# Kernel optimization log

Measured on AMD Instinct MI355X. Metric: run time of the kernel, lower is better.

Reference implementation:

```python
"""Two post-norm (DeepNorm) hybrid decoder layers with parallel head groups.

Each layer: one combined input projection of the residual stream is partitioned
among two head groups that read the same input: a gated DeltaNet linear-attention
group (short causal conv on q/k/v, per-head decay, chunked delta rule, gated
RMSNorm) and a MoBA block-sparse softmax attention group (partial rotary, top-3
fully-past blocks chosen by q . mean(k), plus the causal own block, attended by
gathering the chosen blocks' keys/values). Group outputs are concatenated and
mapped by one output projection; x <- LN(alpha*x + mix). A gated MLP with a causal
depthwise convolution (width 3) between up-projection and activation follows;
x <- LN(alpha*x + ffn).

Inputs: x (BATCH, SEQ, D_MODEL) float32; per-layer parameters stacked on a
leading DEPTH axis. Output: (BATCH, SEQ, D_MODEL).
"""
import jax, jax.numpy as jnp
from jax import lax
import numpy as np

D_MODEL = 1024
BATCH = 8
SEQ = 4096
DEPTH = 2

GDN_HEADS = D_MODEL // 256
GDN_DK = 128
GDN_DV = 128
GDN_CONV = 4
GDN_CHUNK = 64
MOBA_HEADS = D_MODEL // 128
MOBA_DH = 64
MOBA_BLOCK = 256
MOBA_TOPK = 3
MOBA_QCHUNK = 32
ROPE_DIMS = MOBA_DH // 4
ROPE_THETA = 500000.0
GDN_QK_W = GDN_HEADS * GDN_DK
GDN_V_W = GDN_HEADS * GDN_DV
MOBA_W = MOBA_HEADS * MOBA_DH
D_MIX = GDN_V_W + MOBA_W
IN_SPLITS = (GDN_QK_W, GDN_QK_W, GDN_V_W, GDN_HEADS, GDN_HEADS, GDN_V_W, MOBA_W, MOBA_W, MOBA_W)
N_IN = sum(IN_SPLITS)
D_FF = 256 * ((8 * D_MODEL // 3 + 255) // 256)
FFN_CONV = 3
DEEPNORM_ALPHA = (2 * DEPTH) ** 0.25
DEEPNORM_BETA = (8 * DEPTH) ** -0.25
LN_EPS = 1e-5
NORM_EPS = 1e-6


def layer_norm(x, g, b):
    xf = x.astype(jnp.float32)
    mu = xf.mean(-1, keepdims=True)
    var = jnp.square(xf - mu).mean(-1, keepdims=True)
    return ((xf - mu) * lax.rsqrt(var + LN_EPS) * g + b).astype(x.dtype)


def causal_dwconv(x, w):
    k_w = w.shape[0]
    s = x.shape[1]
    xp = jnp.pad(x, ((0, 0), (k_w - 1, 0), (0, 0)))
    return sum(xp[:, j:j + s, :] * w[j] for j in range(k_w))


def l2norm(x):
    return x * lax.rsqrt(jnp.sum(x * x, -1, keepdims=True) + NORM_EPS)


def split_heads(t, n_heads):
    b, s, _ = t.shape
    return t.reshape(b, s, n_heads, -1).transpose(0, 2, 1, 3)


def partial_rotary(x, pos):
    half = ROPE_DIMS // 2
    inv = ROPE_THETA ** (-jnp.arange(half, dtype=jnp.float32) / half)
    ang = pos.astype(jnp.float32)[:, None] * inv[None, :]
    cos = jnp.cos(ang).astype(x.dtype)
    sin = jnp.sin(ang).astype(x.dtype)
    x1, x2, rest = x[..., :half], x[..., half:ROPE_DIMS], x[..., ROPE_DIMS:]
    return jnp.concatenate([x1 * cos - x2 * sin, x2 * cos + x1 * sin, rest], -1)


def gated_delta_rule(q, k, v, g, beta):
    '''Chunked gated delta rule (float32).
    S_t = exp(g_t) (I - beta_t k_t k_t^T) S_{t-1} + beta_t k_t v_t^T ;  o_t = S_t^T q_t
    q,k: [B,H,S,DK]  v: [B,H,S,DV]  g (log decay), beta: [B,H,S]  -> o: [B,H,S,DV]'''
    b_, h, s, dk = q.shape
    dv = v.shape[-1]
    c = GDN_CHUNK
    n = s // c
    q = q * dk ** -0.5
    resh = lambda t: t.reshape(b_, h, n, c, *t.shape[3:])
    q, k, v, g, beta = map(resh, (q, k, v, g, beta))
    g = jnp.cumsum(g, axis=-1)
    idx = jnp.arange(c)
    lower_incl = idx[:, None] >= idx[None, :]
    decay = jnp.exp(jnp.where(lower_incl, g[..., :, None] - g[..., None, :], -jnp.inf))
    k_beta = k * beta[..., None]
    a_strict = jnp.where(idx[:, None] > idx[None, :],
                         jnp.einsum('bhncd,bhnmd->bhncm', k_beta, k) * decay, 0.0)
    t_mat = a_strict + jnp.eye(c, dtype=q.dtype)
    rhs = jnp.concatenate([v * beta[..., None], k_beta * jnp.exp(g)[..., None]], -1)
    sol = lax.linalg.triangular_solve(t_mat, rhs, left_side=True, lower=True, unit_diagonal=True)
    u, w = sol[..., :dv], sol[..., dv:]
    attn_intra = jnp.einsum('bhncd,bhnmd->bhncm', q, k) * decay
    q_dec = q * jnp.exp(g)[..., None]
    g_last = g[..., -1]
    k_dec = k * jnp.exp(g_last[..., None] - g)[..., None]

    def step(state, xs):
        q_c, k_c, u_c, w_c, a_c, gl = xs
        v_new = u_c - jnp.einsum('bhcd,bhde->bhce', w_c, state)
        o = jnp.einsum('bhcd,bhde->bhce', q_c, state) + jnp.einsum('bhcm,bhme->bhce', a_c, v_new)
        state = state * jnp.exp(gl)[..., None, None] + jnp.einsum('bhcd,bhce->bhde', k_c, v_new)
        return state, o

    xs = tuple(jnp.moveaxis(t, 2, 0) for t in (q_dec, k_dec, u, w, attn_intra, g_last))
    s0 = jnp.zeros((b_, h, dk, dv), q.dtype)
    _, o = lax.scan(step, s0, xs)
    return jnp.moveaxis(o, 0, 2).reshape(b_, h, s, dv)


def gdn_mixer(q, k, v, a_logit, b_logit, z, conv_w, a_log, dt_bias, norm_g):
    b_, s, _ = q.shape
    qkv = jax.nn.silu(causal_dwconv(jnp.concatenate([q, k, v], -1), conv_w))
    q, k, v = jnp.split(qkv, [GDN_QK_W, 2 * GDN_QK_W], -1)
    f32 = jnp.float32
    qh = l2norm(split_heads(q, GDN_HEADS).astype(f32))
    kh = l2norm(split_heads(k, GDN_HEADS).astype(f32))
    vh = split_heads(v, GDN_HEADS).astype(f32)
    beta = jax.nn.sigmoid(b_logit.astype(f32)).transpose(0, 2, 1)
    g = (-jnp.exp(a_log.astype(f32)) * jax.nn.softplus(a_logit.astype(f32) + dt_bias.astype(f32))).transpose(0, 2, 1)
    o = gated_delta_rule(qh, kh, vh, g, beta).transpose(0, 2, 1, 3)
    o = o * lax.rsqrt(jnp.mean(o * o, -1, keepdims=True) + NORM_EPS) * norm_g.astype(f32)
    o = o * jax.nn.silu(z.reshape(b_, s, GDN_HEADS, GDN_DV).astype(f32))
    return o.reshape(b_, s, GDN_V_W).astype(q.dtype)


def moba_mixer(q, k, v, pos):
    b_, s, _ = q.shape
    h, dh, blk, qc_len = MOBA_HEADS, MOBA_DH, MOBA_BLOCK, MOBA_QCHUNK
    qh = partial_rotary(split_heads(q, h), pos)
    kh = partial_rotary(split_heads(k, h), pos)
    vh = split_heads(v, h)
    nb = -(-s // blk)
    pad = nb * blk - s
    n_sel = min(MOBA_TOPK, nb)
    kb = jnp.pad(kh, ((0, 0), (0, 0), (0, pad), (0, 0))).reshape(b_, h, nb, blk, dh)
    vb = jnp.pad(vh, ((0, 0), (0, 0), (0, pad), (0, 0))).reshape(b_, h, nb, blk, dh)
    k_mean = kb.mean(axis=3)
    nq = s // qc_len
    q_chunks = jnp.moveaxis(qh.reshape(b_, h, nq, qc_len, dh), 2, 0)
    scale = dh ** -0.5
    bi = jnp.arange(b_)[:, None, None, None]
    hi = jnp.arange(h)[None, :, None, None]
    blk_ids = jnp.arange(nb)
    sel_rank = jnp.arange(n_sel)

    def attend(args):
        q_c, ci = args
        t = ci * qc_len + jnp.arange(qc_len)
        own = (ci * qc_len) // blk
        gate = jnp.einsum('bhqd,bhnd->bhqn', q_c, k_mean).astype(jnp.float32)
        gate = jnp.where(blk_ids < own, gate, -jnp.inf)
        _, sel = lax.top_k(gate, n_sel)
        sel_valid = sel_rank < own
        k_sel = kb[bi, hi, sel]
        v_sel = vb[bi, hi, sel]
        s_sel = jnp.einsum('bhqd,bhqjkd->bhqjk', q_c, k_sel).astype(jnp.float32) * scale
        s_sel = jnp.where(sel_valid[:, None], s_sel, -jnp.inf).reshape(b_, h, qc_len, n_sel * blk)
        k_own = lax.dynamic_index_in_dim(kb, own, axis=2, keepdims=False)
        v_own = lax.dynamic_index_in_dim(vb, own, axis=2, keepdims=False)
        s_own = jnp.einsum('bhqd,bhkd->bhqk', q_c, k_own).astype(jnp.float32) * scale
        key_pos = own * blk + jnp.arange(blk)
        s_own = jnp.where(key_pos[None, :] <= t[:, None], s_own, -jnp.inf)
        p = jax.nn.softmax(jnp.concatenate([s_own, s_sel], -1), axis=-1).astype(v_sel.dtype)
        p_own = p[..., :blk]
        p_sel = p[..., blk:].reshape(b_, h, qc_len, n_sel, blk)
        return (jnp.einsum('bhqk,bhkd->bhqd', p_own, v_own)
                + jnp.einsum('bhqjk,bhqjkd->bhqd', p_sel, v_sel))

    o = lax.map(attend, (q_chunks, jnp.arange(nq)))
    o = jnp.moveaxis(o, 0, 2).reshape(b_, h, s, dh)
    return o.transpose(0, 2, 1, 3).reshape(b_, s, MOBA_W)


def hybrid_layer(x, w_in, gdn_conv_w, gdn_a_log, gdn_dt_bias, gdn_norm_g, w_out,
                 ln1_g, ln1_b, w_up, ffn_conv_w, ffn_conv_b, w_down, ln2_g, ln2_b, pos):
    proj = x @ w_in
    offs = np.cumsum(IN_SPLITS)[:-1].tolist()
    q_a, k_a, v_a, a_logit, b_logit, z, q_b, k_b, v_b = jnp.split(proj, offs, -1)
    o_a = gdn_mixer(q_a, k_a, v_a, a_logit, b_logit, z, gdn_conv_w, gdn_a_log, gdn_dt_bias, gdn_norm_g)
    o_b = moba_mixer(q_b, k_b, v_b, pos)
    mix = jnp.concatenate([o_a, o_b], -1) @ w_out
    x = layer_norm(DEEPNORM_ALPHA * x + mix, ln1_g, ln1_b)
    hid = causal_dwconv(x @ w_up, ffn_conv_w) + ffn_conv_b
    gate, val = jnp.split(hid, 2, -1)
    ffn = (jax.nn.silu(gate) * val) @ w_down
    return layer_norm(DEEPNORM_ALPHA * x + ffn, ln2_g, ln2_b)


def setup_inputs(seed: int = 0) -> dict:
    key = jax.random.key(seed)
    ks = jax.random.split(key, 16)
    f = jnp.float32
    nrm = lambda k, shape, scale: jax.random.normal(k, shape, f) * scale
    x = jax.random.normal(ks[0], (BATCH, SEQ, D_MODEL), f)
    w_in = nrm(ks[1], (DEPTH, D_MODEL, N_IN), D_MODEL ** -0.5)
    gdn_conv_w = nrm(ks[2], (DEPTH, GDN_CONV, 2 * GDN_QK_W + GDN_V_W), GDN_CONV ** -0.5)
    gdn_a_log = jnp.log(jax.random.uniform(ks[3], (DEPTH, GDN_HEADS), f, 1.0, 16.0))
    dt = jnp.exp(jax.random.uniform(ks[4], (DEPTH, GDN_HEADS), f, float(np.log(1e-3)), float(np.log(1e-1))))
    gdn_dt_bias = dt + jnp.log(-jnp.expm1(-dt))
    gdn_norm_g = 1.0 + nrm(ks[5], (DEPTH, GDN_DV), 0.02)
    w_out = nrm(ks[6], (DEPTH, D_MIX, D_MODEL), DEEPNORM_BETA * D_MIX ** -0.5)
    ln1_g = 1.0 + nrm(ks[7], (DEPTH, D_MODEL), 0.02)
    ln1_b = nrm(ks[8], (DEPTH, D_MODEL), 0.02)
    w_up = nrm(ks[9], (DEPTH, D_MODEL, 2 * D_FF), D_MODEL ** -0.5)
    ffn_conv_w = nrm(ks[10], (DEPTH, FFN_CONV, 2 * D_FF), FFN_CONV ** -0.5)
    ffn_conv_b = nrm(ks[11], (DEPTH, 2 * D_FF), 0.01)
    w_down = nrm(ks[12], (DEPTH, D_FF, D_MODEL), DEEPNORM_BETA * D_FF ** -0.5)
    ln2_g = 1.0 + nrm(ks[13], (DEPTH, D_MODEL), 0.02)
    ln2_b = nrm(ks[14], (DEPTH, D_MODEL), 0.02)
    return {'x': x, 'w_in': w_in, 'gdn_conv_w': gdn_conv_w, 'gdn_a_log': gdn_a_log,
            'gdn_dt_bias': gdn_dt_bias, 'gdn_norm_g': gdn_norm_g, 'w_out': w_out,
            'ln1_g': ln1_g, 'ln1_b': ln1_b, 'w_up': w_up, 'ffn_conv_w': ffn_conv_w,
            'ffn_conv_b': ffn_conv_b, 'w_down': w_down, 'ln2_g': ln2_g, 'ln2_b': ln2_b}


def reference(x, w_in, gdn_conv_w, gdn_a_log, gdn_dt_bias, gdn_norm_g, w_out,
              ln1_g, ln1_b, w_up, ffn_conv_w, ffn_conv_b, w_down, ln2_g, ln2_b):
    pos = jnp.arange(x.shape[1], dtype=jnp.int32)
    for l in range(DEPTH):
        x = hybrid_layer(x, w_in[l], gdn_conv_w[l], gdn_a_log[l], gdn_dt_bias[l], gdn_norm_g[l],
                         w_out[l], ln1_g[l], ln1_b[l], w_up[l], ffn_conv_w[l], ffn_conv_b[l],
                         w_down[l], ln2_g[l], ln2_b[l], pos)
    return x
```

## Files before the change

### kernel.hip

```cpp
#include <hip/hip_runtime.h>
#include <hip/hip_cooperative_groups.h>
#include <hip/hip_bf16.h>
#include <cstdio>
#include <cstdint>
#include <cmath>
namespace cg = cooperative_groups;
__device__ __forceinline__ int opaque_tid() { int t = threadIdx.x; asm volatile("" : "+v"(t)); return t; }
namespace pg8 {
#define PG8_LAS __attribute__((address_space(3)))
typedef unsigned short bf16_t;
typedef short bf16x8 __attribute__((ext_vector_type(8)));
typedef float f32x4 __attribute__((ext_vector_type(4)));
typedef unsigned u32x4 __attribute__((ext_vector_type(4)));
constexpr int BM = 256, BK = 64, HALF = 128, HTB = HALF * BK * 2  , STAGE_BYTES = 8 * HTB, NXCD = 8, WGM = 8;

__host__ __device__ __forceinline__ int lds_byte(int r, int c) { const int st = (r >> 4) * 2 + (c >> 5), rr = r & 15, cc = c & 31, ob = rr * 64 + cc * 2; return st * 1024 + (ob ^ (((ob >> 9) & 1) << 5)); }
__host__ __device__ __forceinline__ void stage_rc(int b, int& R, int& C) { const int st = b / 1024, sb = b % 1024, swz = sb ^ (((sb >> 9) & 1) << 5); R = (st >> 1) * 16 + swz / 64; C = (st & 1) * 32 + (swz % 64) / 2; }
__host__ __device__ __forceinline__ int perm32(int rho) { const int n = rho >> 4, i = rho & 15; return 8 * (i >> 2) + 4 * n + (i & 3); }

struct Unit { int pm, pn; };
struct Gemm { const bf16_t* A; const bf16_t* Bt; int M, N, K; };

struct StaticOrder {
    int nM, nN, nwg, G, c;
    __host__ __device__ void init(int M, int N, int G_, int c_) { nM = M / BM; nN = N / BM; nwg = nM * nN; G = G_; c = c_; }
    __host__ __device__ bool next(int i, Unit& u) const {
        const long L = (long)i * G + c; if (L >= nwg) return false;
        int wgid = (int)L; { const int q = nwg / NXCD, r = nwg % NXCD, xcd = wgid % NXCD, off = wgid / NXCD; wgid = (xcd < r ? xcd * (q + 1) : r * (q + 1) + (xcd - r) * q) + off; }
        const int nig = WGM * nN, gid = wgid / nig, fm = gid * WGM, gsz = (nM - fm) < WGM ? (nM - fm) : WGM;
        u.pm = fm + ((wgid % nig) % gsz); u.pn = (wgid % nig) / gsz; return true;
    }
    __device__ __forceinline__ void a_ready(const Unit&) const {}
    __device__ __forceinline__ void done(const Unit&) const {}
};

__device__ __forceinline__ unsigned cvt_pk_bf16(float lo, float hi) { unsigned r; asm volatile("v_cvt_pk_bf16_f32 %0, %1, %2" : "=v"(r) : "v"(lo), "v"(hi)); return r; }
typedef float f32x2 __attribute__((ext_vector_type(2)));
typedef unsigned u32x2 __attribute__((ext_vector_type(2)));
struct EpiBf16 {
    static constexpr bool PERM = true, AFTER_DRAIN = false;
    bf16_t* O; int ldc;
    __device__ __forceinline__ void operator()(const f32x4 (&acc)[2][2][4][2], const Unit& u, int wr, int wc, int fr, int fq) const {
        const int row0 = u.pm * BM + wr * 64 + fr; const int col0 = u.pn * BM + wc * 32 + 8 * fq;
#pragma unroll
        for (int ai = 0; ai < 2; ++ai)
#pragma unroll
            for (int m = 0; m < 4; ++m) { bf16_t* rowp = O + (size_t)(row0 + ai * HALF + m * 16) * ldc + col0;
#pragma unroll
                for (int bj = 0; bj < 2; ++bj) { const f32x4 v0 = acc[ai][bj][m][0], v1 = acc[ai][bj][m][1];
                    u32x4 w; w.x = cvt_pk_bf16(v0[0], v0[1]); w.y = cvt_pk_bf16(v0[2], v0[3]); w.z = cvt_pk_bf16(v1[0], v1[1]); w.w = cvt_pk_bf16(v1[2], v1[3]);
                    *(u32x4*)(rowp + bj * HALF) = w; } }
    }
};
struct EpiResF32 {
    static constexpr bool PERM = false, AFTER_DRAIN = false;
    const float* res; float* out; int ldc; float alpha;
    __device__ __forceinline__ void operator()(const f32x4 (&acc)[2][2][4][2], const Unit& u, int wr, int wc, int fr, int fq) const {
        const int row0 = u.pm * BM + wr * 64 + fr; const int col0 = u.pn * BM + wc * 32 + 4 * fq;
#pragma unroll
// ... 531 lines not shown
        for (int i = 0; i < 8; ++i) {
            const float inv = powf(500000.0f, -(float)i / 8.0f);
            const float ang = (float)pos * inv; float sn, cs; sincosf(ang, &sn, &cs);
            const float q1 = q[i], q2 = q[i + 8], k1 = k[i], k2 = k[i + 8];
            q[i] = q1 * cs - q2 * sn; q[i + 8] = q2 * cs + q1 * sn; k[i] = k1 * cs - k2 * sn; k[i + 8] = k2 * cs + k1 * sn;
        }
    }
    const float C2 = 0.125f * 1.4426950408889634f;
#pragma unroll
    for (int v = 0; v < 4; ++v) { v4u a, c;
#pragma unroll
        for (int e = 0; e < 4; ++e) { a[e] = pk2(q[8 * v + 2 * e] * C2, q[8 * v + 2 * e + 1] * C2); c[e] = pk2(k[8 * v + 2 * e], k[8 * v + 2 * e + 1]); }
        *(v4u*)(qp + 8 * v) = a; *(v4u*)(kp + 8 * v) = c; }
#pragma unroll
    for (int i = 0; i < 32; ++i) tile[r * 65 + 32 * part + i] = k[i];
    __syncthreads();
    { const int d = tid & 63, seg = tid >> 6; float s = 0.f;
#pragma unroll 8
      for (int rr = 0; rr < 32; ++rr) s += tile[(seg * 32 + rr) * 65 + d];
      psum[seg * 64 + d] = s; }
    __syncthreads();
    if (tid < 64) { float s = 0.f;
#pragma unroll
        for (int w = 0; w < 8; ++w) s += psum[w * 64 + tid];
        kmean[((size_t)(b * 8 + h) * 16 + j) * 64 + tid] = s * (1.0f / 256.0f); }
    __syncthreads();
}

__device__ __forceinline__ void moba_select(int b, int h, int qb, const bf16* proj, const float* kmean_bh, unsigned char* lds) {
    const int tid = opaque_tid(), r = tid >> 1, half = tid & 1;
    const bf16* qp = proj + ((size_t)b * SEQL + qb * 256 + r) * NINP + C_QB + h * 64 + 32 * half;
    float q[32];
#pragma unroll
    for (int v = 0; v < 4; ++v) { const v4u a = *(const v4u*)(qp + 8 * v);
#pragma unroll
        for (int e = 0; e < 4; ++e) { q[8 * v + 2 * e] = bf2f((unsigned short)(a[e] & 0xffffu)); q[8 * v + 2 * e + 1] = bf2f((unsigned short)(a[e] >> 16)); } }
    float gate[16];
#pragma unroll
    for (int j = 0; j < 16; ++j) { float sg = -INFINITY;
        if (j < qb) { const float* km = kmean_bh + j * 64 + 32 * half; float a_ = 0.f;
#pragma unroll
            for (int v = 0; v < 8; ++v) { const f32x4 k4 = *(const f32x4*)(km + 4 * v); a_ += q[4 * v] * k4[0] + q[4 * v + 1] * k4[1] + q[4 * v + 2] * k4[2] + q[4 * v + 3] * k4[3]; }
            a_ += __shfl_xor(a_, 1); sg = a_; }
        gate[j] = sg; }
    unsigned selmask = 0u;
#pragma unroll
    for (int rk = 0; rk < 3; ++rk) { float best = -INFINITY; int bi = -1;
#pragma unroll
        for (int j = 0; j < 16; ++j) { const bool ok = (j < qb) && !((selmask >> j) & 1u) && (gate[j] > best); if (ok) { best = gate[j]; bi = j; } }
        if (bi >= 0) selmask |= (1u << bi); }
    if (half == 0) ((unsigned*)(lds + attn_body::SEL_OFF))[r] = selmask;
}
namespace gdn {
constexpr int LQN = 0, LQD = 17408, LKN = 34816, LVBT = 52224, LKBG = 70656, LKDT = 89088, LAF = 107520, LTINV = 124928, LATT = 134144, LGATE = 143360;
constexpr int SQ = 136, ST = 72, SA = 68;
__device__ __forceinline__ bf16x8 ld16(const unsigned char* p) { return *(const bf16x8*)p; }

__device__ __forceinline__ void prep_item(const bf16* proj, unsigned char* rec, float* glast_out, const float* cw, float a_log_h, float dt_bias_h, int b, int h, int n, unsigned char* lds) {
    const int tid = opaque_tid(), lane = tid & 63, wid = tid >> 6, g = lane >> 4, ln = lane & 15;
    bf16* Qn = (bf16*)(lds + LQN); bf16* Qd = (bf16*)(lds + LQD); bf16* Kn = (bf16*)(lds + LKN);
    bf16* VbT = (bf16*)(lds + LVBT); bf16* KbgT = (bf16*)(lds + LKBG); bf16* KdT = (bf16*)(lds + LKDT);
    float* Af = (float*)(lds + LAF); bf16* Wl = (bf16*)(lds + LAF); bf16* Tinv = (bf16*)(lds + LTINV); bf16* Att = (bf16*)(lds + LATT);
    float* gcum = (float*)(lds + LGATE); float* beta = gcum + 64; float* expg = gcum + 128; float* kdf = gcum + 192;
    const int t0 = n * 64; const size_t rowb = (size_t)b * SEQL;
    if (wid == 0) {
        const bf16* pr = proj + (rowb + t0 + lane) * NINP;
        const float al = bf2f(pr[C_AL + h]), bl = bf2f(pr[C_BL + h]);
        const float xx = al + dt_bias_h; const float sp = (xx > 20.f) ? xx : log1pf(expf(xx));
        float gv = -expf(a_log_h) * sp;
#pragma unroll
        for (int o = 1; o < 64; o <<= 1) { const float t = __shfl_up(gv, o); if (lane >= o) gv += t; }
        const float gl = __shfl(gv, 63);
        gcum[lane] = gv; beta[lane] = 1.0f / (1.0f + expf(-bl)); expg[lane] = expf(gv); kdf[lane] = expf(gl - gv);
        if (lane == 0) *glast_out = gl;
    }
    __syncthreads();
    {
        const int r = tid >> 3, part = tid & 7;
        const float be = beta[r], eg = expg[r], kd = kdf[r];
#pragma unroll
        for (int sec = 0; sec < 3; ++sec) {
            const int cb = sec * 512 + h * 128 + part * 16;
            float y[16];
#pragma unroll
            for (int i = 0; i < 16; ++i) y[i] = 0.f;
#pragma unroll
            for (int off = 0; off < 4; ++off) {
                const int t = t0 + r - 3 + off;
                v4u x0 = (v4u){0u, 0u, 0u, 0u}, x1 = x0;
                if (t >= 0) { const bf16* xp = proj + (rowb + t) * NINP + cb; x0 = *(const v4u*)xp; x1 = *(const v4u*)(xp + 8); }
                const float* wp = cw + off * 1536 + cb;
#pragma unroll
                for (int v = 0; v < 4; ++v) { const f32x4 w4 = *(const f32x4*)(wp + 4 * v);
                    const unsigned ua = (v < 2) ? x0[2 * v] : x1[2 * v - 4], ub = (v < 2) ? x0[2 * v + 1] : x1[2 * v - 3];
                    y[4 * v + 0] += w4[0] * bf2f((unsigned short)(ua & 0xffffu)); y[4 * v + 1] += w4[1] * bf2f((unsigned short)(ua >> 16));
                    y[4 * v + 2] += w4[2] * bf2f((unsigned short)(ub & 0xffffu)); y[4 * v + 3] += w4[3] * bf2f((unsigned short)(ub >> 16)); }
            }
            float ssq = 0.f;
#pragma unroll
            for (int i = 0; i < 16; ++i) { y[i] = y[i] / (1.0f + expf(-y[i])); ssq += y[i] * y[i]; }
            if (sec < 2) { ssq += __shfl_xor(ssq, 1); ssq += __shfl_xor(ssq, 2); ssq += __shfl_xor(ssq, 4); }
            const float rs = rsqrtf(ssq + NORM_EPS);
            if (sec == 0) {
                const float sc = rs * 0.08838834764831845f;
                v4u a0, a1, d0, d1;
#pragma unroll
                for (int e = 0; e < 4; ++e) { a0[e] = pk2(y[2 * e] * sc, y[2 * e + 1] * sc); a1[e] = pk2(y[8 + 2 * e] * sc, y[9 + 2 * e] * sc);
                                              d0[e] = pk2(y[2 * e] * sc * eg, y[2 * e + 1] * sc * eg); d1[e] = pk2(y[8 + 2 * e] * sc * eg, y[9 + 2 * e] * sc * eg); }
                *(v4u*)(Qn + r * SQ + part * 16) = a0; *(v4u*)(Qn + r * SQ + part * 16 + 8) = a1;
                *(v4u*)(Qd + r * SQ + part * 16) = d0; *(v4u*)(Qd + r * SQ + part * 16 + 8) = d1;
            } else if (sec == 1) {
                v4u a0, a1;
#pragma unroll
                for (int e = 0; e < 4; ++e) { a0[e] = pk2(y[2 * e] * rs, y[2 * e + 1] * rs); a1[e] = pk2(y[8 + 2 * e] * rs, y[9 + 2 * e] * rs); }
                *(v4u*)(Kn + r * SQ + part * 16) = a0; *(v4u*)(Kn + r * SQ + part * 16 + 8) = a1;
#pragma unroll
                for (int i = 0; i < 16; ++i) { const float kn = y[i] * rs; const int d = part * 16 + i;
                    KbgT[d * ST + r] = (bf16)f2bf(kn * be * eg); KdT[d * ST + r] = (bf16)f2bf(kn * kd); }
            } else {
#pragma unroll
                for (int i = 0; i < 16; ++i) VbT[(part * 16 + i) * ST + r] = (bf16)f2bf(y[i] * be);
            }
        }
    }
    __syncthreads();
    {
        const int Ti = wid >> 1;
#pragma unroll
        for (int tt = 0; tt < 2; ++tt) {
            const int Tj = 2 * (wid & 1) + tt;
            if (Tj > Ti) {
#pragma unroll
                for (int j = 0; j < 4; ++j) { Att[(16 * Ti + 4 * g + j) * ST + 16 * Tj + ln] = 0; Af[(16 * Ti + 4 * g + j) * SA + 16 * Tj + ln] = 0.f; }
            } else {
                f32x4 aK = (f32x4){0.f, 0.f, 0.f, 0.f}, aQ = aK;
#pragma unroll
                for (int kk = 0; kk < 4; ++kk) {
                    const bf16x8 fk = ld16((const unsigned char*)(Kn + (16 * Ti + ln) * SQ + 32 * kk + 8 * g));
                    const bf16x8 fq = ld16((const unsigned char*)(Qn + (16 * Ti + ln) * SQ + 32 * kk + 8 * g));
                    const bf16x8 fb = ld16((const unsigned char*)(Kn + (16 * Tj + ln) * SQ + 32 * kk + 8 * g));
                    aK = mfma16(fk, fb, aK); aQ = mfma16(fq, fb, aQ);
                }
                const int jj = 16 * Tj + ln; const float gj = gcum[jj];
#pragma unroll
                for (int j = 0; j < 4; ++j) { const int i = 16 * Ti + 4 * g + j; const float dcy = expf(fminf(gcum[i] - gj, 0.f));
                    Af[i * SA + jj] = (i > jj) ? beta[i] * aK[j] * dcy : 0.f;
                    Att[i * ST + jj] = (bf16)f2bf((i >= jj) ? aQ[j] * dcy : 0.f); }
            }
        }
    }
    __syncthreads();
    if (wid == 0) {
        float x[64];
        int zv = 0; asm volatile("" : "+v"(zv));
        const float* Afz = Af + zv;
#pragma unroll
        for (int i = 0; i < 64; ++i) {
            const float* ar = Afz + i * SA;
            float s = -Af[i * SA + lane];
#pragma unroll
            for (int j = 0; j < i; ++j) s -= ar[j] * x[j];
            x[i] = s;
            Tinv[i * ST + lane] = (bf16)f2bf(s);
        }
        asm volatile("s_waitcnt lgkmcnt(0)" ::: "memory");
        Tinv[lane * ST + lane] = (bf16)0x3F80u;
    }
    __syncthreads();
    {
        f32x4 aU[4], aW[4];
#pragma unroll
        for (int T = 0; T < 4; ++T) { aU[T] = (f32x4){0.f, 0.f, 0.f, 0.f}; aW[T] = aU[T]; }
#pragma unroll
        for (int kk = 0; kk < 2; ++kk) {
            const bf16x8 bU = ld16((const unsigned char*)(VbT + (16 * wid + ln) * ST + 32 * kk + 8 * g));
            const bf16x8 bW = ld16((const unsigned char*)(KbgT + (16 * wid + ln) * ST + 32 * kk + 8 * g));
#pragma unroll
            for (int T = 0; T < 4; ++T) { const bf16x8 a = ld16((const unsigned char*)(Tinv + (16 * T + ln) * ST + 32 * kk + 8 * g)); aU[T] = mfma16(a, bU, aU[T]); aW[T] = mfma16(a, bW, aW[T]); }
        }
        v4u u0, u1;
        u0[0] = pk2(aU[0][0], aU[0][1]); u0[1] = pk2(aU[0][2], aU[0][3]); u0[2] = pk2(aU[1][0], aU[1][1]); u0[3] = pk2(aU[1][2], aU[1][3]);
        u1[0] = pk2(aU[2][0], aU[2][1]); u1[1] = pk2(aU[2][2], aU[2][3]); u1[2] = pk2(aU[3][0], aU[3][1]); u1[3] = pk2(aU[3][2], aU[3][3]);
        *(v4u*)(rec + (wid * 64 + lane) * 32) = u0; *(v4u*)(rec + (wid * 64 + lane) * 32 + 16) = u1;
#pragma unroll
        for (int T = 0; T < 4; ++T)
#pragma unroll
            for (int j = 0; j < 4; ++j) Wl[(16 * T + 4 * g + j) * SQ + 16 * wid + ln] = (bf16)f2bf(aW[T][j]);
    }
    __syncthreads();
#pragma unroll
    for (int it = 0; it < 7; ++it) {
        const int p = tid + 512 * it;
        const bf16* src; int stride, T, kk, idx; int dst;
        if (p < 1024) { idx = p; src = Wl; stride = SQ; T = idx >> 8; kk = (idx >> 6) & 3; dst = 16384 + idx * 16; }
        else if (p < 2048) { idx = p - 1024; src = Qd; stride = SQ; T = idx >> 8; kk = (idx >> 6) & 3; dst = 32768 + idx * 16; }
        else if (p < 2560) { idx = p - 2048; src = Att; stride = ST; T = idx >> 7; kk = (idx >> 6) & 1; dst = 49152 + idx * 16; }
        else { idx = p - 2560; src = KdT; stride = ST; T = idx >> 7; kk = (idx >> 6) & 1; dst = 57344 + idx * 16; }
        const int l = idx & 63, gg = l >> 4, m = l & 15;
        const bf16* sp = src + (16 * T + m) * stride + 32 * kk + 4 * gg;
        const v2u lo = *(const v2u*)sp, hi = *(const v2u*)(sp + 16);
        v4u o; o[0] = lo[0]; o[1] = lo[1]; o[2] = hi[0]; o[3] = hi[1];
        *(v4u*)(rec + dst) = o;
    }
    __syncthreads();
}

constexpr int SBUF = 57344, SRED = 2 * SBUF;
__device__ __forceinline__ bf16x8 packS(const f32x4& a, const f32x4& b) {
    v4u r; r[0] = pg8::cvt_pk_bf16(a[0], a[1]); r[1] = pg8::cvt_pk_bf16(a[2], a[3]); r[2] = pg8::cvt_pk_bf16(b[0], b[1]); r[3] = pg8::cvt_pk_bf16(b[2], b[3]);
    return __builtin_bit_cast(bf16x8, r);
}
__device__ __forceinline__ void scan_bh(int bh, const unsigned char* gdnbase, const float* glast, const bf16* proj, bf16* concat, const float* normg, unsigned char* lds) {
    const int tid = opaque_tid(), lane = tid & 63, wid = tid >> 6, g = lane >> 4, ln = lane & 15;
    const int b = bh >> 2, h = bh & 3;
    f32x4 S[8];
#pragma unroll
    for (int T = 0; T < 8; ++T) S[T] = (f32x4){0.f, 0.f, 0.f, 0.f};
    const unsigned char* rec0 = gdnbase + (size_t)bh * 64 * CHUNK_REC;
    float* red = (float*)(lds + SRED);
    const float ng = normg[16 * wid + ln];
    v4u st[7];
#pragma unroll
    for (int i = 0; i < 7; ++i) st[i] = *(const v4u*)(rec0 + 16384 + (size_t)(tid + 512 * i) * 16);
#pragma unroll
    for (int i = 0; i < 7; ++i) *(v4u*)(lds + (tid + 512 * i) * 16) = st[i];
    __syncthreads();
    for (int c = 0; c < 64; ++c) {
        const unsigned char* rec = rec0 + (size_t)c * CHUNK_REC;
        const unsigned char* buf = lds + (c & 1) * SBUF;
        if (c + 1 < 64) {
#pragma unroll
            for (int i = 0; i < 7; ++i) st[i] = *(const v4u*)(rec + CHUNK_REC + 16384 + (size_t)(tid + 512 * i) * 16);
        }
        const v4u u0 = *(const v4u*)(rec + (wid * 64 + lane) * 32), u1 = *(const v4u*)(rec + (wid * 64 + lane) * 32 + 16);
        const size_t tokb = (size_t)b * SEQL + c * 64;
        unsigned short zz[16];
#pragma unroll
        for (int T = 0; T < 4; ++T)
#pragma unroll
            for (int j = 0; j < 4; ++j) zz[4 * T + j] = proj[(tokb + 16 * T + 4 * g + j) * NINP + C_Z + h * 128 + 16 * wid + ln];
        const float dec = expf(glast[bh * 64 + c]);
        bf16x8 bS[4];
#pragma unroll
        for (int kk = 0; kk < 4; ++kk) bS[kk] = packS(S[2 * kk], S[2 * kk + 1]);
        f32x4 Vn[4];
#pragma unroll
        for (int T = 0; T < 4; ++T) {
            f32x4 p = (f32x4){0.f, 0.f, 0.f, 0.f};
#pragma unroll
            for (int kk = 0; kk < 4; ++kk) p = mfma16(ld16(buf + ((T * 4 + kk) * 64 + lane) * 16), bS[kk], p);
            const unsigned ua = (T < 2) ? u0[2 * T] : u1[2 * T - 4], ub = (T < 2) ? u0[2 * T + 1] : u1[2 * T - 3];
            Vn[T][0] = bf2f((unsigned short)(ua & 0xffffu)) - p[0]; Vn[T][1] = bf2f((unsigned short)(ua >> 16)) - p[1];
            Vn[T][2] = bf2f((unsigned short)(ub & 0xffffu)) - p[2]; Vn[T][3] = bf2f((unsigned short)(ub >> 16)) - p[3];
        }
        bf16x8 bV[2];
        bV[0] = packS(Vn[0], Vn[1]); bV[1] = packS(Vn[2], Vn[3]);
        f32x4 O[4];
#pragma unroll
        for (int T = 0; T < 4; ++T) {
            f32x4 a = (f32x4){0.f, 0.f, 0.f, 0.f};
#pragma unroll
            for (int kk = 0; kk < 4; ++kk) a = mfma16(ld16(buf + 16384 + ((T * 4 + kk) * 64 + lane) * 16), bS[kk], a);
#pragma unroll
            for (int kk = 0; kk < 2; ++kk) a = mfma16(ld16(buf + 32768 + ((T * 2 + kk) * 64 + lane) * 16), bV[kk], a);
            O[T] = a;
        }
#pragma unroll
        for (int T = 0; T < 8; ++T) {
            f32x4 a = S[T] * dec;
#pragma unroll
            for (int kk = 0; kk < 2; ++kk) a = mfma16(ld16(buf + 40960 + ((T * 2 + kk) * 64 + lane) * 16), bV[kk], a);
            S[T] = a;
        }
#pragma unroll
        for (int T = 0; T < 4; ++T)
#pragma unroll
            for (int j = 0; j < 4; ++j) { float s = O[T][j] * O[T][j]; s += __shfl_xor(s, 1); s += __shfl_xor(s, 2); s += __shfl_xor(s, 4); s += __shfl_xor(s, 8);
                if (ln == 0) red[wid * 64 + 16 * T + 4 * g + j] = s; }
        __syncthreads();
#pragma unroll
        for (int T = 0; T < 4; ++T)
#pragma unroll
            for (int j = 0; j < 4; ++j) { const int row = 16 * T + 4 * g + j; float tot = 0.f;
#pragma unroll
                for (int w = 0; w < 8; ++w) tot += red[w * 64 + row];
                const float rstd = rsqrtf(tot * (1.0f / 128.0f) + NORM_EPS);
                const float z = bf2f(zz[4 * T + j]);
                const float val = O[T][j] * rstd * ng * (z / (1.0f + expf(-z)));
                concat[(tokb + row) * DMODEL + h * 128 + 16 * wid + ln] = (bf16)f2bf(val); }
        if (c + 1 < 64) {
#pragma unroll
            for (int i = 0; i < 7; ++i) *(v4u*)(lds + ((c + 1) & 1) * SBUF + (tid + 512 * i) * 16) = st[i];
        }
        __syncthreads();
    }
}
}
struct Args { Ptrs p; int pad0, pad1; };
#define LP() (&args.p)
#define WSP(off) (LP()->ws + (off))
template <int l> __device__ __forceinline__ void layer_body(const Args& args, cg::grid_group& grid, unsigned char* lds, PG8_LAS unsigned char* ldsl, const int G) {
        { pg8::Gemm gm{(const bf16*)WSP(WS_XBF), (const bf16*)(WSP(WS_W) + (size_t)l * W_LAYER + W_IN), MTOK, NINP, DMODEL}; pg8::StaticOrder S; S.init(MTOK, NINP, G, (int)blockIdx.x);
          pg8::EpiBf16 E{(bf16*)WSP(WS_PROJ), NINP};
          pg8::gemm_phase<pg8::EpiBf16, pg8::StaticOrder, true, true>(ldsl, gm, S, E); }
        grid.sync();
        if (blockIdx.x == 0 && threadIdx.x == 0) ((unsigned*)WSP(WS_CTL))[64 + l] = 0u;
        for (int it = blockIdx.x; it < 2048; it += G) {
            const int n = it & 63, h = (it >> 6) & 3, b = it >> 8;
            const Ptrs* pp = LP();
            gdn::prep_item((const bf16*)(pp->ws + WS_PROJ), pp->ws + WS_GDN + (size_t)it * CHUNK_REC, (float*)(pp->ws + WS_GLAST) + it, pp->conv_w + (size_t)l * 4 * 1536, pp->a_log[l * 4 + h], pp->dt_bias[l * 4 + h], b, h, n, lds);
        }
        for (int it = blockIdx.x; it < 1024; it += G) moba_prep_item((bf16*)WSP(WS_PROJ), (float*)WSP(WS_KMEAN), it, lds);
        grid.sync();
        if (blockIdx.x < 32) { const Ptrs* pp = LP(); gdn::scan_bh((int)blockIdx.x, pp->ws + WS_GDN, (const float*)(pp->ws + WS_GLAST), (const bf16*)(pp->ws + WS_PROJ), (bf16*)(pp->ws + WS_XBF), pp->norm_g + l * 128, lds); }
        {
            volatile unsigned* sh_u = (volatile unsigned*)(lds + 90112);
            for (;;) {
                __syncthreads();
                if (threadIdx.x == 0) *sh_u = atomicAdd((unsigned*)WSP(WS_CTL) + 64 + l, 1u);
                __syncthreads();
                const unsigned u = (unsigned)__builtin_amdgcn_readfirstlane((int)*sh_u);
                if (u >= 1024u) break;
                const int qb = 15 - (int)(u >> 6), bh = (int)(u & 63u), b = bh >> 3, h = bh & 7;
                const bf16* proj = (const bf16*)WSP(WS_PROJ);
                moba_select(b, h, qb, proj, (const float*)WSP(WS_KMEAN) + (size_t)bh * 16 * 64, lds);
                __syncthreads();
                attn_body::attn_unit<8>(b, h, qb, (const attn_body::bf16*)(proj + C_QB), (const attn_body::bf16*)(proj + C_KB), (const attn_body::bf16*)(proj + C_VB),
                                        (attn_body::bf16*)((bf16*)WSP(WS_XBF) + 512), (char*)lds);
            }
        }
        grid.sync();
        { const Ptrs* pp = LP();
          pg8::Gemm gm{(const bf16*)(pp->ws + WS_XBF), (const bf16*)(pp->ws + WS_W + (size_t)l * W_LAYER + W_OUT), MTOK, DMODEL, DMODEL}; pg8::StaticOrder S; S.init(MTOK, DMODEL, G, (int)blockIdx.x);
          pg8::EpiResF32 E{(l == 0) ? pp->x : (const float*)pp->out, (float*)(pp->ws + WS_YX), DMODEL, ALPHA};
          pg8::gemm_phase<pg8::EpiResF32, pg8::StaticOrder, true, true>(ldsl, gm, S, E); }
        grid.sync();
        { const Ptrs* pp = LP(); ln_phase((const float*)(pp->ws + WS_YX), (float*)(pp->ws + WS_YX), (bf16*)(pp->ws + WS_XBF), pp->ln1_g + l * DMODEL, pp->ln1_b + l * DMODEL, G); }
        grid.sync();
        { const Ptrs* pp = LP();
          pg8::Gemm gm{(const bf16*)(pp->ws + WS_XBF), (const bf16*)(pp->ws + WS_W + (size_t)l * W_LAYER + W_UP), MTOK, NUP, DMODEL}; pg8::StaticOrder S; S.init(MTOK, NUP, G, (int)blockIdx.x);
          pg8::EpiUpConv E{(bf16*)(pp->ws + WS_ACT), (float*)(pp->ws + WS_EDGE), pp->fconv_w + (size_t)l * 3 * NUP, pp->fconv_b + (size_t)l * NUP};
          pg8::gemm_phase<pg8::EpiUpConv, pg8::StaticOrder, true, true>(ldsl, gm, S, E); }
        grid.sync();
        { const Ptrs* pp = LP(); fix_phase((const float*)(pp->ws + WS_EDGE), (bf16*)(pp->ws + WS_ACT), pp->fconv_w + (size_t)l * 3 * NUP, pp->fconv_b + (size_t)l * NUP, G); }
        grid.sync();
        { const Ptrs* pp = LP();
          pg8::Gemm gm{(const bf16*)(pp->ws + WS_ACT), (const bf16*)(pp->ws + WS_W + (size_t)l * W_LAYER + W_DOWN), MTOK, DMODEL, DFF}; pg8::StaticOrder S; S.init(MTOK, DMODEL, G, (int)blockIdx.x);
          pg8::EpiResF32 E{(const float*)(pp->ws + WS_YX), (float*)(pp->ws + WS_YX), DMODEL, ALPHA};
          pg8::gemm_phase<pg8::EpiResF32, pg8::StaticOrder, true, true>(ldsl, gm, S, E); }
        grid.sync();
        { const Ptrs* pp = LP(); ln_phase((const float*)(pp->ws + WS_YX), pp->out, (bf16*)(pp->ws + WS_XBF), pp->ln2_g + l * DMODEL, pp->ln2_b + l * DMODEL, G); }
        if (l + 1 < NLAYER) grid.sync();
}
__global__ void __launch_bounds__(NTHREADS, 2) hybrid_fwd(Args args) {
    extern __shared__ __attribute__((aligned(16))) unsigned char lds[];
    cg::grid_group grid = cg::this_grid();
    const int G = gridDim.x;
    PG8_LAS unsigned char* ldsl = (PG8_LAS unsigned char*)lds;

    { const Ptrs P = *LP(); p0_prologue(P, lds, G); }
    grid.sync();

    layer_body<0>(args, grid, lds, ldsl, G);
    layer_body<1>(args, grid, lds, ldsl, G);
}

extern "C" void kernel_launch(void* const* d_in, const int* in_sizes, int n_in, void* d_out, int out_size, void* d_ws, size_t ws_size, hipStream_t stream) {
    static int grid = 0;
    if (grid == 0) {
        if (n_in != 15 || ws_size < WS_END) { fprintf(stderr, "kernel_launch: unexpected inputs (n_in %d, ws %zu)\n", n_in, ws_size); grid = -1; return; }
        int dev = 0, cus = 0, per_cu = 0;
        hipGetDevice(&dev); hipDeviceGetAttribute(&cus, hipDeviceAttributeMultiprocessorCount, dev);
        if (hipFuncSetAttribute((const void*)hybrid_fwd, hipFuncAttributeMaxDynamicSharedMemorySize, LDS_BYTES) != hipSuccess) { fprintf(stderr, "kernel_launch: hipFuncSetAttribute failed\n"); grid = -1; return; }
        if (hipOccupancyMaxActiveBlocksPerMultiprocessor(&per_cu, (const void*)hybrid_fwd, NTHREADS, LDS_BYTES) != hipSuccess || per_cu < 1) { fprintf(stderr, "kernel_launch: occupancy query says %d\n", per_cu); per_cu = 1; }
        (void)hipGetLastError();
        grid = cus;
        if (grid < 64) grid = 64;
    }
    if (grid < 0) return;
    Args a{};
    const float* const* in = (const float* const*)d_in;
    a.p.x = in[0]; a.p.w_in = in[1]; a.p.conv_w = in[2]; a.p.a_log = in[3]; a.p.dt_bias = in[4]; a.p.norm_g = in[5]; a.p.w_out = in[6];
    a.p.ln1_g = in[7]; a.p.ln1_b = in[8]; a.p.w_up = in[9]; a.p.fconv_w = in[10]; a.p.fconv_b = in[11]; a.p.w_down = in[12]; a.p.ln2_g = in[13]; a.p.ln2_b = in[14];
    a.p.out = (float*)d_out; a.p.ws = (unsigned char*)d_ws;
    void* kargs[] = {&a};
    hipError_t e = hipLaunchCooperativeKernel((const void*)hybrid_fwd, dim3(grid), dim3(NTHREADS), kargs, LDS_BYTES, stream);
    if (e != hipSuccess) fprintf(stderr, "kernel_launch: cooperative launch failed: %s (grid %d)\n", hipGetErrorString(e), grid);
}
```

Before: 4.513 ms.

## Replace serial triangular solve with MFMA doubling and pipeline scan gate/output staging

The per-chunk inverse of (I + A), previously a single-wave forward substitution, is now computed by all waves as a Neumann-series product using repeated squaring of the strictly lower triangular matrix with MFMA in bf16, ping-ponging LDS slots. The GDN scan now prefetches the next chunk's gate z rows and decay values, stages the gated output in LDS and writes it back coalesced one iteration later. It also uses DPP row reductions and fast exp/rcp. PROBE_MASK macros, which default to off, are added for timing individual phases by repeating them. Intermediate products rounded to bf16 in the squaring may cost accuracy.

```diff
diff --git a/kernel.hip b/kernel.hip
--- a/kernel.hip
+++ b/kernel.hip
@@ -5,6 +5,9 @@
 #include <cstdint>
 #include <cmath>
 namespace cg = cooperative_groups;
+#ifndef PROBE_MASK
+#define PROBE_MASK 0
+#endif
 __device__ __forceinline__ int opaque_tid() { int t = threadIdx.x; asm volatile("" : "+v"(t)); return t; }
 namespace pg8 {
 #define PG8_LAS __attribute__((address_space(3)))
@@ -642,7 +645,8 @@
     if (half == 0) ((unsigned*)(lds + attn_body::SEL_OFF))[r] = selmask;
 }
 namespace gdn {
-constexpr int LQN = 0, LQD = 17408, LKN = 34816, LVBT = 52224, LKBG = 70656, LKDT = 89088, LAF = 107520, LTINV = 124928, LATT = 134144, LGATE = 143360;
+constexpr int LQD = 0, LQN = 17408, LKN = 34816, LVBT = 52224, LKBG = 70656, LKDT = 89088, LAF = 107520, LTINV = 124928, LATT = 134144, LGATE = 143360, LSLOT5 = 144384;
+constexpr int SLOT0 = LQN, SLOT1 = LQN + 9216, SLOT2 = LQN + 18432;
 constexpr int SQ = 136, ST = 72, SA = 68;
 __device__ __forceinline__ bf16x8 ld16(const unsigned char* p) { return *(const bf16x8*)p; }
 
@@ -716,47 +720,72 @@
     __syncthreads();
     {
         const int Ti = wid >> 1;
+        f32x4 aK[2], aQ[2];
 #pragma unroll
         for (int tt = 0; tt < 2; ++tt) {
             const int Tj = 2 * (wid & 1) + tt;
-            if (Tj > Ti) {
-#pragma unroll
-                for (int j = 0; j < 4; ++j) { Att[(16 * Ti + 4 * g + j) * ST + 16 * Tj + ln] = 0; Af[(16 * Ti + 4 * g + j) * SA + 16 * Tj + ln] = 0.f; }
-            } else {
-                f32x4 aK = (f32x4){0.f, 0.f, 0.f, 0.f}, aQ = aK;
+            aK[tt] = (f32x4){0.f, 0.f, 0.f, 0.f}; aQ[tt] = aK[tt];
+            if (Tj <= Ti) {
 #pragma unroll
                 for (int kk = 0; kk < 4; ++kk) {
                     const bf16x8 fk = ld16((const unsigned char*)(Kn + (16 * Ti + ln) * SQ + 32 * kk + 8 * g));
                     const bf16x8 fq = ld16((const unsigned char*)(Qn + (16 * Ti + ln) * SQ + 32 * kk + 8 * g));
                     const bf16x8 fb = ld16((const unsigned char*)(Kn + (16 * Tj + ln) * SQ + 32 * kk + 8 * g));
-                    aK = mfma16(fk, fb, aK); aQ = mfma16(fq, fb, aQ);
+                    aK[tt] = mfma16(fk, fb, aK[tt]); aQ[tt] = mfma16(fq, fb, aQ[tt]);
                 }
-                const int jj = 16 * Tj + ln; const float gj = gcum[jj];
-#pragma unroll
-                for (int j = 0; j < 4; ++j) { const int i = 16 * Ti + 4 * g + j; const float dcy = expf(fminf(gcum[i] - gj, 0.f));
-                    Af[i * SA + jj] = (i > jj) ? beta[i] * aK[j] * dcy : 0.f;
-                    Att[i * ST + jj] = (bf16)f2bf((i >= jj) ? aQ[j] * dcy : 0.f); }
             }
         }
-    }
-    __syncthreads();
-    if (wid == 0) {
-        float x[64];
-        int zv = 0; asm volatile("" : "+v"(zv));
-        const float* Afz = Af + zv;
-#pragma unroll
-        for (int i = 0; i < 64; ++i) {
-            const float* ar = Afz + i * SA;
-            float s = -Af[i * SA + lane];
-#pragma unroll
-            for (int j = 0; j < i; ++j) s -= ar[j] * x[j];
-            x[i] = s;
-            Tinv[i * ST + lane] = (bf16)f2bf(s);
-        }
-        asm volatile("s_waitcnt lgkmcnt(0)" ::: "memory");
-        Tinv[lane * ST + lane] = (bf16)0x3F80u;
-    }
-    __syncthreads();
+        __syncthreads();
+        bf16* Prow[2] = {(bf16*)(lds + SLOT0), (bf16*)(lds + SLOT2)}; bf16* Ptr[2] = {(bf16*)(lds + SLOT1), (bf16*)(lds + LAF)};
+        bf16* Rb[2] = {(bf16*)(lds + LSLOT5), (bf16*)(lds + LTINV)};
+        f32x4 racc[2];
+#pragma unroll
+        for (int tt = 0; tt < 2; ++tt) {
+            const int Tj = 2 * (wid & 1) + tt; const int jj = 16 * Tj + ln; const float gj = gcum[jj];
+            unsigned short nb[4];
+#pragma unroll
+            for (int j = 0; j < 4; ++j) { const int i = 16 * Ti + 4 * g + j; const float dcy = expf(fminf(gcum[i] - gj, 0.f));
+                const float nv = (i > jj) ? -(beta[i] * aK[tt][j] * dcy) : 0.f;
+                Att[i * ST + jj] = (bf16)f2bf((i >= jj) ? aQ[tt][j] * dcy : 0.f);
+                racc[tt][j] = nv + ((i == jj) ? 1.f : 0.f);
+                nb[j] = (unsigned short)f2bf(nv);
+                Prow[0][i * ST + jj] = nb[j]; Rb[0][i * ST + jj] = (bf16)f2bf(racc[tt][j]); }
+            v2u tw; tw[0] = (unsigned)nb[0] | ((unsigned)nb[1] << 16); tw[1] = (unsigned)nb[2] | ((unsigned)nb[3] << 16);
+            *(v2u*)(Ptr[0] + jj * ST + 16 * Ti + 4 * g) = tw;
+        }
+        __syncthreads();
+#pragma unroll
+        for (int t = 1; t <= 5; ++t) {
+            const int ps = (t - 1) & 1, pd = t & 1;
+            f32x4 pn[2];
+#pragma unroll
+            for (int tt = 0; tt < 2; ++tt) {
+                const int Tj = 2 * (wid & 1) + tt; f32x4 a = (f32x4){0.f, 0.f, 0.f, 0.f};
+#pragma unroll
+                for (int kk = 0; kk < 2; ++kk) a = mfma16(ld16((const unsigned char*)(Prow[ps] + (16 * Ti + ln) * ST + 32 * kk + 8 * g)), ld16((const unsigned char*)(Ptr[ps] + (16 * Tj + ln) * ST + 32 * kk + 8 * g)), a);
+                pn[tt] = a;
+            }
+#pragma unroll
+            for (int tt = 0; tt < 2; ++tt) {
+                const int Tj = 2 * (wid & 1) + tt; const int jj = 16 * Tj + ln;
+                const unsigned w0 = pk2(pn[tt][0], pn[tt][1]), w1 = pk2(pn[tt][2], pn[tt][3]);
+                Prow[pd][(16 * Ti + 4 * g + 0) * ST + jj] = (bf16)(w0 & 0xffffu); Prow[pd][(16 * Ti + 4 * g + 1) * ST + jj] = (bf16)(w0 >> 16);
+                Prow[pd][(16 * Ti + 4 * g + 2) * ST + jj] = (bf16)(w1 & 0xffffu); Prow[pd][(16 * Ti + 4 * g + 3) * ST + jj] = (bf16)(w1 >> 16);
+                v2u tw; tw[0] = w0; tw[1] = w1; *(v2u*)(Ptr[pd] + jj * ST + 16 * Ti + 4 * g) = tw;
+            }
+            __syncthreads();
+#pragma unroll
+            for (int tt = 0; tt < 2; ++tt) {
+                const int Tj = 2 * (wid & 1) + tt; const int jj = 16 * Tj + ln; f32x4 a = racc[tt];
+#pragma unroll
+                for (int kk = 0; kk < 2; ++kk) a = mfma16(ld16((const unsigned char*)(Rb[ps] + (16 * Ti + ln) * ST + 32 * kk + 8 * g)), ld16((const unsigned char*)(Ptr[pd] + (16 * Tj + ln) * ST + 32 * kk + 8 * g)), a);
+                racc[tt] = a;
+#pragma unroll
+                for (int j = 0; j < 4; ++j) Rb[pd][(16 * Ti + 4 * g + j) * ST + jj] = (bf16)f2bf(a[j]);
+            }
+            __syncthreads();
+        }
+    }
     {
         f32x4 aU[4], aW[4];
 #pragma unroll
@@ -795,10 +824,17 @@
     __syncthreads();
 }
 
-constexpr int SBUF = 57344, SRED = 2 * SBUF;
+constexpr int SREC = 57344, SZ = 272, SBUF = SREC + 64 * SZ, SRED = 2 * SBUF;
 __device__ __forceinline__ bf16x8 packS(const f32x4& a, const f32x4& b) {
     v4u r; r[0] = pg8::cvt_pk_bf16(a[0], a[1]); r[1] = pg8::cvt_pk_bf16(a[2], a[3]); r[2] = pg8::cvt_pk_bf16(b[0], b[1]); r[3] = pg8::cvt_pk_bf16(b[2], b[3]);
     return __builtin_bit_cast(bf16x8, r);
+}
+__device__ __forceinline__ float row16_sum(float v) {
+    v += __builtin_bit_cast(float, __builtin_amdgcn_update_dpp(0, __builtin_bit_cast(int, v), 0x128, 0xf, 0xf, false));
+    v += __builtin_bit_cast(float, __builtin_amdgcn_update_dpp(0, __builtin_bit_cast(int, v), 0x124, 0xf, 0xf, false));
+    v += __builtin_bit_cast(float, __builtin_amdgcn_update_dpp(0, __builtin_bit_cast(int, v), 0x122, 0xf, 0xf, false));
+    v += __builtin_bit_cast(float, __builtin_amdgcn_update_dpp(0, __builtin_bit_cast(int, v), 0x121, 0xf, 0xf, false));
+    return v;
 }
 __device__ __forceinline__ void scan_bh(int bh, const unsigned char* gdnbase, const float* glast, const bf16* proj, bf16* concat, const float* normg, unsigned char* lds) {
     const int tid = opaque_tid(), lane = tid & 63, wid = tid >> 6, g = lane >> 4, ln = lane & 15;
@@ -809,27 +845,36 @@
     const unsigned char* rec0 = gdnbase + (size_t)bh * 64 * CHUNK_REC;
     float* red = (float*)(lds + SRED);
     const float ng = normg[16 * wid + ln];
-    v4u st[7];
+    const size_t tok0 = (size_t)b * SEQL;
+    const int zr0 = tid >> 4, zs = tid & 15;
+    const bf16* zsrc = proj + (tok0 + zr0) * NINP + C_Z + h * 128 + zs * 8;
+    bf16* odst = concat + (tok0 + zr0) * DMODEL + h * 128 + zs * 8;
+    v4u st[9];
 #pragma unroll
     for (int i = 0; i < 7; ++i) st[i] = *(const v4u*)(rec0 + 16384 + (size_t)(tid + 512 * i) * 16);
+    st[7] = *(const v4u*)zsrc; st[8] = *(const v4u*)(zsrc + (size_t)32 * NINP);
+    v4u u0 = *(const v4u*)(rec0 + (wid * 64 + lane) * 32), u1 = *(const v4u*)(rec0 + (wid * 64 + lane) * 32 + 16);
+    float gl = glast[bh * 64];
 #pragma unroll
     for (int i = 0; i < 7; ++i) *(v4u*)(lds + (tid + 512 * i) * 16) = st[i];
+    *(v4u*)(lds + SREC + zr0 * SZ + zs * 16) = st[7]; *(v4u*)(lds + SREC + (zr0 + 32) * SZ + zs * 16) = st[8];
     __syncthreads();
     for (int c = 0; c < 64; ++c) {
-        const unsigned char* rec = rec0 + (size_t)c * CHUNK_REC;
-        const unsigned char* buf = lds + (c & 1) * SBUF;
-        if (c + 1 < 64) {
-#pragma unroll
-            for (int i = 0; i < 7; ++i) st[i] = *(const v4u*)(rec + CHUNK_REC + 16384 + (size_t)(tid + 512 * i) * 16);
-        }
-        const v4u u0 = *(const v4u*)(rec + (wid * 64 + lane) * 32), u1 = *(const v4u*)(rec + (wid * 64 + lane) * 32 + 16);
-        const size_t tokb = (size_t)b * SEQL + c * 64;
-        unsigned short zz[16];
-#pragma unroll
-        for (int T = 0; T < 4; ++T)
-#pragma unroll
-            for (int j = 0; j < 4; ++j) zz[4 * T + j] = proj[(tokb + 16 * T + 4 * g + j) * NINP + C_Z + h * 128 + 16 * wid + ln];
-        const float dec = expf(glast[bh * 64 + c]);
+        unsigned char* buf = lds + (c & 1) * SBUF;
+        unsigned char* obuf = lds + ((c + 1) & 1) * SBUF;
+        const int cn = (c + 1 < 64) ? c + 1 : 63, cp = (c > 0) ? c - 1 : 0;
+        const unsigned char* recn = rec0 + (size_t)cn * CHUNK_REC;
+        const float gln = glast[bh * 64 + cn];
+#pragma unroll
+        for (int i = 0; i < 7; ++i) st[i] = *(const v4u*)(recn + 16384 + (size_t)(tid + 512 * i) * 16);
+        { const bf16* zp = zsrc + (size_t)cn * 64 * NINP; st[7] = *(const v4u*)zp; st[8] = *(const v4u*)(zp + (size_t)32 * NINP); }
+        const v4u un0 = *(const v4u*)(recn + (wid * 64 + lane) * 32), un1 = *(const v4u*)(recn + (wid * 64 + lane) * 32 + 16);
+        {
+            const v4u o0 = *(const v4u*)(obuf + SREC + zr0 * SZ + zs * 16), o1 = *(const v4u*)(obuf + SREC + (zr0 + 32) * SZ + zs * 16);
+            bf16* od = odst + (size_t)cp * 64 * DMODEL;
+            *(v4u*)od = o0; *(v4u*)(od + (size_t)32 * DMODEL) = o1;
+        }
+        const float dec = __expf(gl);
         bf16x8 bS[4];
 #pragma unroll
         for (int kk = 0; kk < 4; ++kk) bS[kk] = packS(S[2 * kk], S[2 * kk + 1]);
@@ -865,25 +910,33 @@
 #pragma unroll
         for (int T = 0; T < 4; ++T)
 #pragma unroll
-            for (int j = 0; j < 4; ++j) { float s = O[T][j] * O[T][j]; s += __shfl_xor(s, 1); s += __shfl_xor(s, 2); s += __shfl_xor(s, 4); s += __shfl_xor(s, 8);
-                if (ln == 0) red[wid * 64 + 16 * T + 4 * g + j] = s; }
+            for (int j = 0; j < 4; ++j) { const float s = row16_sum(O[T][j] * O[T][j]); if (ln == 0) red[(16 * T + 4 * g + j) * 8 + wid] = s; }
         __syncthreads();
+        bf16* zt = (bf16*)(buf + SREC);
 #pragma unroll
         for (int T = 0; T < 4; ++T)
 #pragma unroll
-            for (int j = 0; j < 4; ++j) { const int row = 16 * T + 4 * g + j; float tot = 0.f;
-#pragma unroll
-                for (int w = 0; w < 8; ++w) tot += red[w * 64 + row];
+            for (int j = 0; j < 4; ++j) { const int row = 16 * T + 4 * g + j;
+                const f32x4 r0 = *(const f32x4*)(red + row * 8), r1 = *(const f32x4*)(red + row * 8 + 4);
+                const float tot = ((r0[0] + r0[1]) + (r0[2] + r0[3])) + ((r1[0] + r1[1]) + (r1[2] + r1[3]));
                 const float rstd = rsqrtf(tot * (1.0f / 128.0f) + NORM_EPS);
-                const float z = bf2f(zz[4 * T + j]);
-                const float val = O[T][j] * rstd * ng * (z / (1.0f + expf(-z)));
-                concat[(tokb + row) * DMODEL + h * 128 + 16 * wid + ln] = (bf16)f2bf(val); }
-        if (c + 1 < 64) {
-#pragma unroll
-            for (int i = 0; i < 7; ++i) *(v4u*)(lds + ((c + 1) & 1) * SBUF + (tid + 512 * i) * 16) = st[i];
-        }
+                bf16* zp = zt + row * (SZ / 2) + 16 * wid + ln;
+                const float z = bf2f(*zp);
+                const float val = O[T][j] * rstd * ng * z * __builtin_amdgcn_rcpf(1.0f + __expf(-z));
+                *zp = (bf16)f2bf(val); }
+#pragma unroll
+        for (int i = 0; i < 7; ++i) *(v4u*)(obuf + (tid + 512 * i) * 16) = st[i];
+        *(v4u*)(obuf + SREC + zr0 * SZ + zs * 16) = st[7]; *(v4u*)(obuf + SREC + (zr0 + 32) * SZ + zs * 16) = st[8];
         __syncthreads();
-    }
+        u0 = un0; u1 = un1; gl = gln;
+    }
+    {
+        const unsigned char* obuf = lds + SBUF;
+        const v4u o0 = *(const v4u*)(obuf + SREC + zr0 * SZ + zs * 16), o1 = *(const v4u*)(obuf + SREC + (zr0 + 32) * SZ + zs * 16);
+        bf16* od = odst + (size_t)63 * 64 * DMODEL;
+        *(v4u*)od = o0; *(v4u*)(od + (size_t)32 * DMODEL) = o1;
+    }
+    __syncthreads();
 }
 }
 struct Args { Ptrs p; int pad0, pad1; };
@@ -892,9 +945,11 @@
 template <int l> __device__ __forceinline__ void layer_body(const Args& args, cg::grid_group& grid, unsigned char* lds, PG8_LAS unsigned char* ldsl, const int G) {
         { pg8::Gemm gm{(const bf16*)WSP(WS_XBF), (const bf16*)(WSP(WS_W) + (size_t)l * W_LAYER + W_IN), MTOK, NINP, DMODEL}; pg8::StaticOrder S; S.init(MTOK, NINP, G, (int)blockIdx.x);
           pg8::EpiBf16 E{(bf16*)WSP(WS_PROJ), NINP};
-          pg8::gemm_phase<pg8::EpiBf16, pg8::StaticOrder, true, true>(ldsl, gm, S, E); }
+          pg8::gemm_phase<pg8::EpiBf16, pg8::StaticOrder, true, true>(ldsl, gm, S, E);
+          if (PROBE_MASK & 1) { __syncthreads(); pg8::gemm_phase<pg8::EpiBf16, pg8::StaticOrder, true, true>(ldsl, gm, S, E); } }
         grid.sync();
-        if (blockIdx.x == 0 && threadIdx.x == 0) ((unsigned*)WSP(WS_CTL))[64 + l] = 0u;
+        if (blockIdx.x == 0 && threadIdx.x == 0) { ((unsigned*)WSP(WS_CTL))[64 + l] = 0u; ((unsigned*)WSP(WS_CTL))[80 + l] = 0u; }
+        for (int rep_ = 0; rep_ < ((PROBE_MASK & 2) ? 2 : 1); ++rep_)
         for (int it = blockIdx.x; it < 2048; it += G) {
             const int n = it & 63, h = (it >> 6) & 3, b = it >> 8;
             const Ptrs* pp = LP();
@@ -902,12 +957,13 @@
         }
         for (int it = blockIdx.x; it < 1024; it += G) moba_prep_item((bf16*)WSP(WS_PROJ), (float*)WSP(WS_KMEAN), it, lds);
         grid.sync();
-        if (blockIdx.x < 32) { const Ptrs* pp = LP(); gdn::scan_bh((int)blockIdx.x, pp->ws + WS_GDN, (const float*)(pp->ws + WS_GLAST), (const bf16*)(pp->ws + WS_PROJ), (bf16*)(pp->ws + WS_XBF), pp->norm_g + l * 128, lds); }
+        for (int rep_ = 0; rep_ < ((PROBE_MASK & (4 | 64 | 128)) ? 2 : 1); ++rep_) {
+        if (blockIdx.x < 32 && (rep_ == 0 || (PROBE_MASK & (4 | 64)))) { const Ptrs* pp = LP(); gdn::scan_bh((int)blockIdx.x, pp->ws + WS_GDN, (const float*)(pp->ws + WS_GLAST), (const bf16*)(pp->ws + WS_PROJ), (bf16*)(pp->ws + WS_XBF), pp->norm_g + l * 128, lds); }
         {
             volatile unsigned* sh_u = (volatile unsigned*)(lds + 90112);
-            for (;;) {
+            if (rep_ == 0 || (PROBE_MASK & (4 | 128))) for (;;) {
                 __syncthreads();
-                if (threadIdx.x == 0) *sh_u = atomicAdd((unsigned*)WSP(WS_CTL) + 64 + l, 1u);
+                if (threadIdx.x == 0) *sh_u = atomicAdd((unsigned*)WSP(WS_CTL) + 64 + 16 * rep_ + l, 1u);
                 __syncthreads();
                 const unsigned u = (unsigned)__builtin_amdgcn_readfirstlane((int)*sh_u);
                 if (u >= 1024u) break;
@@ -919,18 +975,21 @@
                                         (attn_body::bf16*)((bf16*)WSP(WS_XBF) + 512), (char*)lds);
             }
         }
+        }
         grid.sync();
         { const Ptrs* pp = LP();
           pg8::Gemm gm{(const bf16*)(pp->ws + WS_XBF), (const bf16*)(pp->ws + WS_W + (size_t)l * W_LAYER + W_OUT), MTOK, DMODEL, DMODEL}; pg8::StaticOrder S; S.init(MTOK, DMODEL, G, (int)blockIdx.x);
           pg8::EpiResF32 E{(l == 0) ? pp->x : (const float*)pp->out, (float*)(pp->ws + WS_YX), DMODEL, ALPHA};
-          pg8::gemm_phase<pg8::EpiResF32, pg8::StaticOrder, true, true>(ldsl, gm, S, E); }
+          pg8::gemm_phase<pg8::EpiResF32, pg8::StaticOrder, true, true>(ldsl, gm, S, E);
+          if (PROBE_MASK & 16) { __syncthreads(); pg8::gemm_phase<pg8::EpiResF32, pg8::StaticOrder, true, true>(ldsl, gm, S, E); } }
         grid.sync();
         { const Ptrs* pp = LP(); ln_phase((const float*)(pp->ws + WS_YX), (float*)(pp->ws + WS_YX), (bf16*)(pp->ws + WS_XBF), pp->ln1_g + l * DMODEL, pp->ln1_b + l * DMODEL, G); }
         grid.sync();
         { const Ptrs* pp = LP();
           pg8::Gemm gm{(const bf16*)(pp->ws + WS_XBF), (const bf16*)(pp->ws + WS_W + (size_t)l * W_LAYER + W_UP), MTOK, NUP, DMODEL}; pg8::StaticOrder S; S.init(MTOK, NUP, G, (int)blockIdx.x);
           pg8::EpiUpConv E{(bf16*)(pp->ws + WS_ACT), (float*)(pp->ws + WS_EDGE), pp->fconv_w + (size_t)l * 3 * NUP, pp->fconv_b + (size_t)l * NUP};
-          pg8::gemm_phase<pg8::EpiUpConv, pg8::StaticOrder, true, true>(ldsl, gm, S, E); }
+          pg8::gemm_phase<pg8::EpiUpConv, pg8::StaticOrder, true, true>(ldsl, gm, S, E);
+          if (PROBE_MASK & 8) { __syncthreads(); pg8::gemm_phase<pg8::EpiUpConv, pg8::StaticOrder, true, true>(ldsl, gm, S, E); } }
         grid.sync();
         { const Ptrs* pp = LP(); fix_phase((const float*)(pp->ws + WS_EDGE), (bf16*)(pp->ws + WS_ACT), pp->fconv_w + (size_t)l * 3 * NUP, pp->fconv_b + (size_t)l * NUP, G); }
         grid.sync();
@@ -939,7 +998,8 @@
           pg8::EpiResF32 E{(const float*)(pp->ws + WS_YX), (float*)(pp->ws + WS_YX), DMODEL, ALPHA};
           pg8::gemm_phase<pg8::EpiResF32, pg8::StaticOrder, true, true>(ldsl, gm, S, E); }
         grid.sync();
-        { const Ptrs* pp = LP(); ln_phase((const float*)(pp->ws + WS_YX), pp->out, (bf16*)(pp->ws + WS_XBF), pp->ln2_g + l * DMODEL, pp->ln2_b + l * DMODEL, G); }
+        { const Ptrs* pp = LP(); ln_phase((const float*)(pp->ws + WS_YX), pp->out, (bf16*)(pp->ws + WS_XBF), pp->ln2_g + l * DMODEL, pp->ln2_b + l * DMODEL, G);
+          if (PROBE_MASK & 32) ln_phase((const float*)(pp->ws + WS_YX), pp->out, (bf16*)(pp->ws + WS_XBF), pp->ln2_g + l * DMODEL, pp->ln2_b + l * DMODEL, G); }
         if (l + 1 < NLAYER) grid.sync();
 }
 __global__ void __launch_bounds__(NTHREADS, 2) hybrid_fwd(Args args) {
```

After: 3.866 ms. -14.3%, faster.
